# Optimization experiments

Hardware: AMD Instinct MI355X
Metric: run time of the kernel (lower is better)

The kernel has to match this reference:

```python
"""Hybrid streaming-encoder block: parallel RWKV-7 time mixing and DSA-style
indexer-selected sparse attention, merged by per-channel sigmoid gates.

Inputs:
  x : (BATCH, SEQ, D_MODEL) float32 residual stream
  c : (BATCH, D_MODEL) float32 per-sequence conditioning vector
  learned parameters stacked over DEPTH.
Output:
  (BATCH, SEQ, D_MODEL) float32

Per layer:
  shift, scale, gate = adaLN(c)
  h = RMSNorm(x) * (1 + scale) + shift
  p = h @ W_in   (one combined projection, columns partitioned among branches)
  y_a = RWKV7(p_a) * silu(g_a) @ W_a_out
  y_b = DSA(p_b)   * silu(g_b) @ W_b_out
  m = sigmoid(p_ga) * y_a + sigmoid(p_gb) * y_b
  x = x + gate * (m @ W_o)
All mixing is chunk-causal with CHUNK = 64.
"""
import jax, jax.numpy as jnp
from jax import lax

D_MODEL = 1024
BATCH = 1
SEQ = 16384
DEPTH = 1

CHUNK = 64
HEAD_DIM = 64
RWKV_HEADS = 8
D_RWKV = RWKV_HEADS * HEAD_DIM
DECAY_LORA = 64
ICLR_LORA = 64
DECAY_SCALE = 0.606531
GN_EPS = 64e-5
ATT_HEADS = 8
D_ATT = ATT_HEADS * HEAD_DIM
IDX_HEADS = 8
IDX_DIM = 64
TOPK_MAX = 256
Q_BLOCK = 128
NORM_EPS = 1e-6

N_RWKV_COLS = 3 * D_RWKV + DECAY_LORA + ICLR_LORA + D_RWKV
N_DSA_COLS = 3 * D_ATT + D_ATT + IDX_HEADS * IDX_DIM + IDX_DIM + IDX_HEADS
N_MERGE_COLS = 2 * D_MODEL
N_IN = N_RWKV_COLS + N_DSA_COLS + N_MERGE_COLS
RWKV_SPLITS = (D_RWKV, 2 * D_RWKV, 3 * D_RWKV, 3 * D_RWKV + DECAY_LORA,
               3 * D_RWKV + DECAY_LORA + ICLR_LORA)
DSA_SPLITS = (D_ATT, 2 * D_ATT, 3 * D_ATT, 4 * D_ATT,
              4 * D_ATT + IDX_HEADS * IDX_DIM,
              4 * D_ATT + IDX_HEADS * IDX_DIM + IDX_DIM)


def rms_norm(x, g, eps=NORM_EPS):
    xf = x.astype(jnp.float32)
    y = xf * lax.rsqrt(jnp.mean(xf * xf, axis=-1, keepdims=True) + eps)
    return (y * g.astype(jnp.float32)).astype(x.dtype)


def rwkv7_time_mix(pa, mu, w0, w_up, a0, a_up, k_k, k_a, r_k, gn_w, gn_b):
    """pa: (B, S, N_RWKV_COLS) projected columns. Returns y (B,S,D_RWKV), gate path (B,S,D_RWKV)."""
    B, S, _ = pa.shape
    prev = jnp.pad(pa, ((0, 0), (1, 0), (0, 0)))[:, :S]
    pa = pa + mu * (prev - pa)
    r, k, v, wd, ad, g = jnp.split(pa, RWKV_SPLITS, axis=-1)
    w = jnp.exp(-DECAY_SCALE * jax.nn.sigmoid((w0 + jnp.tanh(wd) @ w_up).astype(jnp.float32)))
    a = jax.nn.sigmoid((a0 + ad @ a_up).astype(jnp.float32))
    kk = (k * k_k).astype(jnp.float32).reshape(B, S, RWKV_HEADS, HEAD_DIM)
    kk = kk / jnp.maximum(jnp.linalg.norm(kk, axis=-1, keepdims=True), 1e-12)
    k = (k * (1.0 + (a - 1.0) * k_a)).astype(jnp.float32)
    hs = lambda t: t.astype(jnp.float32).reshape(B, S, RWKV_HEADS, HEAD_DIM)
    r_h, w_h, k_h, v_h, a_h = hs(r), hs(w), hs(k), hs(v), hs(a)
    b_h = kk * a_h
    tm = lambda t: jnp.moveaxis(t, 1, 0)

    def step(state, inp):
        r_t, w_t, k_t, v_t, nkk_t, b_t = inp
        sa = jnp.einsum('bhvk,bhk->bhv', state, nkk_t)
        state = (state * w_t[:, :, None, :]
                 + sa[..., None] * b_t[:, :, None, :]
                 + v_t[..., None] * k_t[:, :, None, :])
        y_t = jnp.einsum('bhvk,bhk->bhv', state, r_t)
        return state, y_t

    s0 = jnp.zeros((B, RWKV_HEADS, HEAD_DIM, HEAD_DIM), jnp.float32)
    _, y = lax.scan(step, s0, (tm(r_h), tm(w_h), tm(k_h), tm(v_h), tm(-kk), tm(b_h)))
    y = jnp.moveaxis(y, 0, 1)
    mean = jnp.mean(y, axis=-1, keepdims=True)
    var = jnp.mean(jnp.square(y - mean), axis=-1, keepdims=True)
    y = (y - mean) * lax.rsqrt(var + GN_EPS)
    y = y * gn_w.reshape(RWKV_HEADS, HEAD_DIM) + gn_b.reshape(RWKV_HEADS, HEAD_DIM)
    bonus = jnp.sum(r_h * k_h * r_k.astype(jnp.float32), axis=-1, keepdims=True) * v_h
    y = (y + bonus).reshape(B, S, D_RWKV).astype(pa.dtype)
    return y, g


def dsa_sparse_attention(q, k, v, iq, ik, iw):
    """q,k,v: (B,S,H,hd) (q,k already RMS-normalised); iq: (B,S,IDX_HEADS,IDX_DIM);
    ik: (B,S,IDX_DIM); iw: (B,S,IDX_HEADS). Returns (B,S,H,hd)."""
    B, S, H, Dh = q.shape
    topk = min(TOPK_MAX, S // 4)
    nb = S // Q_BLOCK
    key_chunk = jnp.arange(S) // CHUNK
    ik32 = ik.astype(jnp.float32)
    iw32 = iw.astype(jnp.float32) * (IDX_HEADS ** -0.5)
    blocks = lambda t: jnp.moveaxis(t.reshape((B, nb, Q_BLOCK) + t.shape[2:]), 1, 0)
    q_pos = jnp.arange(S).reshape(nb, Q_BLOCK)
    scale = HEAD_DIM ** -0.5

    def block_fn(args):
        qb, iqb, iwb, pos = args
        q_chunk = pos // CHUNK
        sc = jnp.einsum('bqhd,bsd->bqhs', iqb.astype(jnp.float32), ik32) * (IDX_DIM ** -0.5)
        idx_score = jnp.einsum('bqhs,bqh->bqs', jax.nn.relu(sc), iwb)
        adm = key_chunk[None, :] <= q_chunk[:, None]
        idx_score = jnp.where(adm[None], idx_score, -jnp.inf)
        _, sel = lax.top_k(idx_score, topk)
        valid = (sel // CHUNK) <= q_chunk[None, :, None]
        k_sel = jax.vmap(lambda kb, ib: kb[ib])(k, sel)
        v_sel = jax.vmap(lambda vb, ib: vb[ib])(v, sel)
        logits = jnp.einsum('bqhd,bqkhd->bqhk', qb.astype(jnp.float32),
                            k_sel.astype(jnp.float32)) * scale
        logits = jnp.where(valid[:, :, None, :], logits, -jnp.inf)
        p = jax.nn.softmax(logits, axis=-1)
        return jnp.einsum('bqhk,bqkhd->bqhd', p, v_sel.astype(jnp.float32)).astype(q.dtype)

    out = lax.map(block_fn, (blocks(q), blocks(iq), blocks(iw32), q_pos))
    return jnp.moveaxis(out, 0, 1).reshape(B, S, H, Dh)


def hybrid_layer(x, c, norm_w, w_ada, b_ada, w_in, mu, w0, w_up, a0, a_up, k_k, k_a,
                 r_k, gn_w, gn_b, q_gain, k_gain, w_a_out, w_b_out, w_o):
    B, S, D = x.shape
    mod = jax.nn.silu(c) @ w_ada + b_ada
    shift, scale, gate = jnp.split(mod, 3, axis=-1)
    h = rms_norm(x, norm_w) * (1.0 + scale[:, None, :]) + shift[:, None, :]
    p = h @ w_in
    pa = p[..., :N_RWKV_COLS]
    pb = p[..., N_RWKV_COLS:N_RWKV_COLS + N_DSA_COLS]
    pg = p[..., N_RWKV_COLS + N_DSA_COLS:]
    ya, ga = rwkv7_time_mix(pa, mu, w0, w_up, a0, a_up, k_k, k_a, r_k, gn_w, gn_b)
    ya = (ya * jax.nn.silu(ga)) @ w_a_out
    q, k, v, gb, iq, ik, iw = jnp.split(pb, DSA_SPLITS, axis=-1)
    heads = lambda t: t.reshape(B, S, ATT_HEADS, HEAD_DIM)
    q = rms_norm(heads(q), q_gain)
    k = rms_norm(heads(k), k_gain)
    v = heads(v)
    iq = iq.reshape(B, S, IDX_HEADS, IDX_DIM)
    yb = dsa_sparse_attention(q, k, v, iq, ik, iw).reshape(B, S, D_ATT)
    yb = (yb * jax.nn.silu(gb)) @ w_b_out
    gm_a, gm_b = jnp.split(pg, 2, axis=-1)
    merged = jax.nn.sigmoid(gm_a) * ya + jax.nn.sigmoid(gm_b) * yb
    out = merged @ w_o
    return x + gate[:, None, :] * out


def setup_inputs(seed: int = 0) -> dict:
    key = jax.random.key(seed)
    ks = jax.random.split(key, 24)
    nrm = lambda k, shape, s: jax.random.normal(k, shape, jnp.float32) * s
    L = DEPTH
    return {
        "x": nrm(ks[0], (BATCH, SEQ, D_MODEL), 1.0),
        "c": nrm(ks[1], (BATCH, D_MODEL), 1.0),
        "norm_w": 1.0 + nrm(ks[2], (L, D_MODEL), 0.02),
        "w_ada": nrm(ks[3], (L, D_MODEL, 3 * D_MODEL), 0.5 * D_MODEL ** -0.5),
        "b_ada": nrm(ks[4], (L, 3 * D_MODEL), 0.02),
        "w_in": nrm(ks[5], (L, D_MODEL, N_IN), D_MODEL ** -0.5),
        "mu": jax.random.uniform(ks[6], (L, N_RWKV_COLS), jnp.float32),
        "w0": nrm(ks[7], (L, D_RWKV), 0.5),
        "w_up": nrm(ks[8], (L, DECAY_LORA, D_RWKV), 0.5 * DECAY_LORA ** -0.5),
        "a0": nrm(ks[9], (L, D_RWKV), 0.1),
        "a_up": nrm(ks[10], (L, ICLR_LORA, D_RWKV), 0.5 * ICLR_LORA ** -0.5),
        "k_k": 0.85 + nrm(ks[11], (L, D_RWKV), 0.05),
        "k_a": 1.0 + nrm(ks[12], (L, D_RWKV), 0.05),
        "r_k": nrm(ks[13], (L, RWKV_HEADS, HEAD_DIM), 0.1),
        "gn_w": 1.0 + nrm(ks[14], (L, D_RWKV), 0.02),
        "gn_b": nrm(ks[15], (L, D_RWKV), 0.02),
        "q_gain": 1.0 + nrm(ks[16], (L, HEAD_DIM), 0.02),
        "k_gain": 1.0 + nrm(ks[17], (L, HEAD_DIM), 0.02),
        "w_a_out": nrm(ks[18], (L, D_RWKV, D_MODEL), D_RWKV ** -0.5),
        "w_b_out": nrm(ks[19], (L, D_ATT, D_MODEL), D_ATT ** -0.5),
        "w_o": nrm(ks[20], (L, D_MODEL, D_MODEL), D_MODEL ** -0.5),
    }


def reference(x, c, norm_w, w_ada, b_ada, w_in, mu, w0, w_up, a0, a_up, k_k, k_a,
              r_k, gn_w, gn_b, q_gain, k_gain, w_a_out, w_b_out, w_o):
    for l in range(DEPTH):
        x = hybrid_layer(x, c, norm_w[l], w_ada[l], b_ada[l], w_in[l], mu[l], w0[l],
                         w_up[l], a0[l], a_up[l], k_k[l], k_k[l] * 0.0 + k_a[l] if False else k_a[l],
                         r_k[l], gn_w[l], gn_b[l], q_gain[l], k_gain[l],
                         w_a_out[l], w_b_out[l], w_o[l])
    return x
```

## Files before the change

### kernel.hip

```cpp
#include <hip/hip_runtime.h>
#include <stdint.h>
#include <stdio.h>

typedef unsigned short bf16_t;
typedef short bf16x8 __attribute__((ext_vector_type(8)));
typedef float f32x16 __attribute__((ext_vector_type(16)));
typedef float f32x4 __attribute__((ext_vector_type(4)));
typedef float f32x2 __attribute__((ext_vector_type(2)));
typedef unsigned u32x4 __attribute__((ext_vector_type(4)));
typedef unsigned u32x2 __attribute__((ext_vector_type(2)));

#ifndef N_LAUNCHES
#define N_LAUNCHES 7
#endif

constexpr int M_TOK = 16384, DM = 1024;
constexpr int NW = 6912;
constexpr int NP = 4864;
constexpr int NTHR = 512;
constexpr int LDS_BYTES = 160 * 1024;
constexpr int C_R = 0, C_K = 512, C_V = 1024, C_WD = 1536, C_AD = 1600, C_G = 1664;
constexpr int C_Q = 2176, C_AK = 2688, C_AV = 3200, C_GB = 3712, C_IQ = 4224, C_IK = 4736, C_IW = 4800;
constexpr size_t WS_CTL = 0, WS_MOD = 16384, WS_WTIN = 32768;
constexpr size_t WS_WTA = WS_WTIN + (size_t)NW * 1024 * 2;
// ... 11 lines not shown
constexpr size_t WS_END = WS_GL + 2048 * 64 * 4;
constexpr size_t WS_RM = WS_H;
constexpr size_t WS_RC = WS_H + (size_t)2048 * 8192;
static_assert(WS_END <= 268435456ull, "workspace");

struct Args {
    const float *x, *c, *norm_w, *w_ada, *b_ada, *w_in, *mu, *w0, *w_up, *a0, *a_up, *k_k, *k_a, *r_k, *gn_w, *gn_b, *q_gain, *k_gain, *w_a_out, *w_b_out, *w_o;
    float* out; unsigned char* ws; int ph_lo, ph_hi;
};

__device__ __forceinline__ float bf2f(unsigned short b) { return __uint_as_float(((unsigned)b) << 16); }
typedef __bf16 bf16x2_t __attribute__((ext_vector_type(2)));
__device__ __forceinline__ unsigned short f2bf(float f) { return __builtin_bit_cast(unsigned short, (__bf16)f); }
__device__ __forceinline__ unsigned pack2(float lo, float hi) { bf16x2_t v; v.x = (__bf16)lo; v.y = (__bf16)hi; return __builtin_bit_cast(unsigned, v); }
__device__ __forceinline__ float lo2f(unsigned w) { return __uint_as_float(w << 16); }
__device__ __forceinline__ float hi2f(unsigned w) { return __uint_as_float(w & 0xffff0000u); }
__device__ __forceinline__ float sigmoidf_(float x) { return 1.f / (1.f + __expf(-x)); }
__device__ __forceinline__ float tanhf_(float x) { return 1.f - 2.f * __builtin_amdgcn_rcpf(1.f + __expf(2.f * x)); }
__device__ __forceinline__ float wave_sum(float v) {
#pragma unroll
    for (int o = 32; o > 0; o >>= 1) v += __shfl_xor(v, o);
    return v;
}
template <int CTRL, int RM, int BM>
__device__ __forceinline__ unsigned dppu(unsigned v) { return (unsigned)__builtin_amdgcn_update_dpp(0, (int)v, CTRL, RM, BM, false); }
template <int CTRL>
__device__ __forceinline__ float dppf(float v) { return __int_as_float(__builtin_amdgcn_update_dpp(0, __float_as_int(v), CTRL, 0xf, 0xf, false)); }
__device__ __forceinline__ float sum4_dpp(float v) { v += dppf<0xB1>(v); v += dppf<0x4E>(v); return v; }
__device__ __forceinline__ float sum8_dpp(float v) { v += dppf<0xB1>(v); v += dppf<0x4E>(v); v += dppf<0x141>(v); return v; }
__device__ __forceinline__ unsigned wave_incl_scan_dpp(unsigned v) {
    unsigned s = v + dppu<0x111, 0xf, 0xf>(v);
    s += dppu<0x112, 0xf, 0xf>(v);
    s += dppu<0x113, 0xf, 0xf>(v);
    s += dppu<0x114, 0xf, 0xe>(s);
    s += dppu<0x118, 0xf, 0xc>(s);
    s += dppu<0x142, 0xa, 0xf>(s);
    s += dppu<0x143, 0xc, 0xf>(s);
    return s;
}
__device__ __forceinline__ unsigned wave_or_dpp(unsigned v) {
    v |= dppu<0xB1, 0xf, 0xf>(v); v |= dppu<0x4E, 0xf, 0xf>(v);
    v |= dppu<0x114, 0xf, 0xf>(v); v |= dppu<0x118, 0xf, 0xf>(v);
    v |= dppu<0x142, 0xa, 0xf>(v); v |= dppu<0x143, 0xc, 0xf>(v);
    return (unsigned)__builtin_amdgcn_readlane((int)v, 63);
}
__device__ __forceinline__ unsigned f2key(float f) { unsigned u = __float_as_uint(f); return (u & 0x80000000u) ? ~u : (u | 0x80000000u); }
__device__ __forceinline__ void wave_lds_sync() { __builtin_amdgcn_wave_barrier(); asm volatile("s_waitcnt lgkmcnt(0)" ::: "memory"); __builtin_amdgcn_wave_barrier(); }

template <int MODE>
__device__ __forceinline__ void convert_weightT(const float* __restrict__ src, int K, int Nsrc, bf16_t* __restrict__ dst, int Ndst, float* tile, int wg, int nwg) {
    const int ntn = Ndst / 64, ntk = K / 64;
    int tid_ = threadIdx.x; asm volatile("" : "+v"(tid_)); const int tid = tid_;
    for (int it = wg; it < ntn * ntk; it += nwg) {
        const int tn = it % ntn, tk = it / ntn;
        const int n0 = tn * 64, k0 = tk * 64;
        __syncthreads();
        {
            const int nn = tid & 63, kk0 = tid >> 6;
            const int np = n0 + nn, g = np >> 6, rho = np & 63;
            const int c = (MODE == 2) ? np : ((g << 6) + 16 * ((rho >> 2) & 3) + 4 * (rho >> 4) + (rho & 3));
            int sc = c;
            if (MODE == 1) sc = (c < 4808) ? c : ((c < 4864) ? -1 : c - 56);
#pragma unroll
            for (int i8 = 0; i8 < 8; ++i8) {
                const int kk = kk0 + 8 * i8;
                float v = (sc >= 0) ? src[(size_t)(k0 + kk) * Nsrc + sc] : 0.f;
                tile[kk * 65 + nn] = v;
            }
        }
        __syncthreads();
        {
            const int wn = tid >> 3, kq = tid & 7;
            u32x4 o;
            o.x = pack2(tile[(8 * kq + 0) * 65 + wn], tile[(8 * kq + 1) * 65 + wn]);
            o.y = pack2(tile[(8 * kq + 2) * 65 + wn], tile[(8 * kq + 3) * 65 + wn]);
            o.z = pack2(tile[(8 * kq + 4) * 65 + wn], tile[(8 * kq + 5) * 65 + wn]);
            o.w = pack2(tile[(8 * kq + 6) * 65 + wn], tile[(8 * kq + 7) * 65 + wn]);
            *(u32x4*)(dst + (size_t)(n0 + wn) * K + k0 + 8 * kq) = o;
        }
    }
}

__device__ __forceinline__ void convert_weightF(const float* __restrict__ src, int K, int Nsrc, bf16_t* __restrict__ dst, int Ndst, float* tile, int wg, int nwg) {
    const int ntn = Ndst / 64, ntk = K / 64, KS = K / 16;
    int tid_ = threadIdx.x; asm volatile("" : "+v"(tid_)); const int tid = tid_;
    for (int it = wg; it < ntn * ntk; it += nwg) {
        const int tn = it % ntn, tk = it / ntn;
        const int n0 = tn * 64, k0 = tk * 64;
        __syncthreads();
        {
            const int nn = tid & 63, kk0 = tid >> 6;
            const int np = n0 + nn, g = np >> 5, rho = np & 31;
            const int c = (g << 5) + 16 * ((rho >> 2) & 1) + (rho & 3) + 4 * (rho >> 3);
#pragma unroll
            for (int i8 = 0; i8 < 8; ++i8) { const int kk = kk0 + 8 * i8; tile[kk * 65 + nn] = src[(size_t)(k0 + kk) * Nsrc + c]; }
        }
        __syncthreads();
        {
            const int ln = tid & 63, blk = tid >> 6, Rl = blk >> 2, ksl = blk & 3;
            const int nn = 32 * Rl + (ln & 31), kb = 16 * ksl + 8 * (ln >> 5);
            u32x4 o;
            o.x = pack2(tile[(kb + 0) * 65 + nn], tile[(kb + 1) * 65 + nn]); o.y = pack2(tile[(kb + 2) * 65 + nn], tile[(kb + 3) * 65 + nn]);
            o.z = pack2(tile[(kb + 4) * 65 + nn], tile[(kb + 5) * 65 + nn]); o.w = pack2(tile[(kb + 6) * 65 + nn], tile[(kb + 7) * 65 + nn]);
            *(u32x4*)(dst + ((size_t)((n0 / 32 + Rl) * KS + k0 / 16 + ksl) * 64 + ln) * 8) = o;
        }
    }
}

__device__ __forceinline__ void phase_ada(const Args& a, float* lds, int wg, int nwg) {
    int tid_ = threadIdx.x; asm volatile("" : "+v"(tid_)); const int tid = tid_, lane = tid & 63, wave = tid >> 6;
    float* mod = (float*)(a.ws + WS_MOD);
    __syncthreads();
    for (int i = tid; i < 1024; i += NTHR) { float v = a.c[i]; lds[i] = v / (1.f + expf(-v)); }
    __syncthreads();
    for (int cg = wg; cg < 256; cg += nwg) {
        const int j0 = cg * 12;
        float acc[12];
#pragma unroll
        for (int j = 0; j < 12; ++j) acc[j] = 0.f;
        for (int k = tid; k < 1024; k += NTHR) {
            const float s = lds[k];
            const float* row = a.w_ada + (size_t)k * 3072 + j0;
            const f32x4 v0 = *(const f32x4*)row, v1 = *(const f32x4*)(row + 4), v2 = *(const f32x4*)(row + 8);
            acc[0] += s * v0.x; acc[1] += s * v0.y; acc[2] += s * v0.z; acc[3] += s * v0.w;
            acc[4] += s * v1.x; acc[5] += s * v1.y; acc[6] += s * v1.z; acc[7] += s * v1.w;
            acc[8] += s * v2.x; acc[9] += s * v2.y; acc[10] += s * v2.z; acc[11] += s * v2.w;
        }
#pragma unroll
        for (int j = 0; j < 12; ++j) acc[j] = wave_sum(acc[j]);
        if (lane == 0) {
#pragma unroll
            for (int j = 0; j < 12; ++j) lds[1024 + wave * 12 + j] = acc[j];
        }
        __syncthreads();
        if (tid < 12) {
            float s = a.b_ada[j0 + tid];
#pragma unroll
            for (int w = 0; w < 8; ++w) s += lds[1024 + w * 12 + tid];
            mod[j0 + tid] = s;
        }
        __syncthreads();
    }
}

__device__ __forceinline__ void phase_h(const Args& a, int wg, int nwg) {
    int tid_ = threadIdx.x; asm volatile("" : "+v"(tid_)); const int tid = tid_, lane = tid & 63, wave = tid >> 6;
    const float* mod = (const float*)(a.ws + WS_MOD);
    bf16_t* H = (bf16_t*)(a.ws + WS_H);
    f32x4 nw[4], sc1[4], sh[4];
#pragma unroll
    for (int i = 0; i < 4; ++i) {
        const int col = 256 * i + 4 * lane;
        nw[i] = *(const f32x4*)(a.norm_w + col);
        sh[i] = *(const f32x4*)(mod + col);
        sc1[i] = *(const f32x4*)(mod + 1024 + col);
        sc1[i] = sc1[i] + 1.0f;
    }
    for (int row = wg * 8 + wave; row < M_TOK; row += nwg * 8) {
        f32x4 v[4]; float ss = 0.f;
#pragma unroll
        for (int i = 0; i < 4; ++i) {
            v[i] = *(const f32x4*)(a.x + (size_t)row * 1024 + 256 * i + 4 * lane);
            ss += v[i].x * v[i].x + v[i].y * v[i].y + v[i].z * v[i].z + v[i].w * v[i].w;
        }
        ss = wave_sum(ss);
        const float rstd = rsqrtf(ss * (1.f / 1024.f) + 1e-6f);
#pragma unroll
        for (int i = 0; i < 4; ++i) {
            const f32x4 y = v[i] * rstd * nw[i];
            const f32x4 hv = y * sc1[i] + sh[i];
            u32x2 o; o.x = pack2(hv.x, hv.y); o.y = pack2(hv.z, hv.w);
            *(u32x2*)(H + (size_t)row * 1024 + 256 * i + 4 * lane) = o;
        }
    }
}

__device__ __forceinline__ f32x16 zero16() { f32x16 z;
#pragma unroll
    for (int r = 0; r < 16; ++r) z[r] = 0.f;
    return z; }
__device__ __forceinline__ int swz128(int row, int kc) { return row * 128 + ((kc ^ ((row >> 1) & 7)) << 4); }

__device__ __forceinline__ void phase_gemm1(const Args& a, unsigned char* lds, int wg, int nwg) {
    const bf16_t* Wt = (const bf16_t*)(a.ws + WS_WTIN);
    const bf16_t* H = (const bf16_t*)(a.ws + WS_H);
    bf16_t* P = (bf16_t*)(a.ws + WS_P);
    bf16_t* G = (bf16_t*)a.out;
// ... 855 lines not shown
                unsigned total;
                unsigned pos = wave_excl_scan(kc, lane, total);
                float sv[TK_NE]; unsigned iv[TK_NE];
#pragma unroll
                for (int i = 0; i < TK_NE; ++i) { const unsigned j = TK_NE * lane + i; sv[i] = cs[qi * TK_CAP + j]; iv[i] = (unsigned)ci[qi * TK_CAP + j]; }
                wave_lds_sync();
#pragma unroll
                for (int i = 0; i < TK_NE; ++i) {
                    const bool keep = valid[i] && u[i] >= thr;
                    const int slot = keep ? (qi * TK_CAP + (int)pos) : (32 * TK_CAP + lane);
                    cs[slot] = sv[i]; ci[slot] = (unsigned short)iv[i];
                    pos += keep ? 1u : 0u;
                }
                wave_lds_sync();
                if (hi == hq) {
                    const float tf = thr ? __uint_as_float((thr & 0x80000000u) ? (thr & 0x7fffffffu) : ~thr) : -INFINITY;
                    if (rd) { taus[1] = tf; cnt[1] = total; } else { taus[0] = tf; cnt[0] = total; }
                }
            }
            pass = 1;
            continue;
        }
        if (pass == 1) {
            if (cnt[0] < 256u || cnt[1] < 256u) flag[4] = 1u;
            __syncthreads();
            if (flag[4] == 0u) break;
            pass = 2;
            continue;
        }
        break;
        }
#pragma unroll 1
        for (int qq = 0; qq < 4; ++qq) {
            const int rd = qq >> 1, hq = qq & 1;
            const unsigned cq = __builtin_amdgcn_readlane(rd ? cnt[1] : cnt[0], 32 * hq);
            const int qi = 4 * wave + qq;
            unsigned u[TK_NE]; bool valid[TK_NE]; unsigned iv[TK_NE];
#pragma unroll
            for (int i = 0; i < TK_NE; ++i) {
                const unsigned j = TK_NE * lane + i;
                valid[i] = j < cq;
                u[i] = f2key(cs[qi * TK_CAP + j]);
                iv[i] = (unsigned)ci[qi * TK_CAP + j];
            }
            const SelOut so = wave_select<true>(u, valid, cq, hist, lane, 256u, 0u);
            const unsigned need = 256u - so.cgt;
            unsigned ge = 0u, gg = 0u;
#pragma unroll
            for (int i = 0; i < TK_NE; ++i) { ge += (valid[i] && u[i] == so.thr) ? 1u : 0u; gg += (valid[i] && u[i] > so.thr) ? 1u : 0u; }
            unsigned tot;
            const unsigned ebase = wave_excl_scan(ge, lane, tot);
            const unsigned etake = ebase >= need ? 0u : ((need - ebase) < ge ? (need - ebase) : ge);
            unsigned pos = wave_excl_scan(gg + etake, lane, tot);
            unsigned er = ebase;
            unsigned short* dst = slots + qq * 256;
#pragma unroll
            for (int i = 0; i < TK_NE; ++i) {
                const bool gt = valid[i] && u[i] > so.thr, eq = valid[i] && u[i] == so.thr;
                const bool take = gt || (eq && er < need);
                if (take && pos < 256u) dst[pos] = (unsigned short)iv[i];
                pos += take ? 1u : 0u; er += eq ? 1u : 0u;
            }
        }
        }
        wave_lds_sync();
        asm volatile("" : "+v"(tid_));
#pragma unroll 1
        for (int qq = 0; qq < 4; ++qq) attn_query(P, a.ws + WS_KV, YB, t0 + 4 * wave + qq, n < 256 ? n : 256, slots + qq * 256, rw, tid_ & 63);
    }
}

__device__ __forceinline__ int swzrow(int row, int chunk, int rowbytes) { return row * rowbytes + ((chunk ^ (row & 15)) << 4); }

__device__ __forceinline__ void phase_out(const Args& a, unsigned char* lds, int wg, int nwg) {
    const bf16_t* YA = (const bf16_t*)(a.ws + WS_YA);
    const bf16_t* YB = (const bf16_t*)(a.ws + WS_YB);
    const bf16_t* WfA = (const bf16_t*)(a.ws + WS_WTA);
    const bf16_t* WfB = (const bf16_t*)(a.ws + WS_WTB);
    const bf16_t* WfO = (const bf16_t*)(a.ws + WS_WTO);
    bf16_t* P = (bf16_t*)(a.ws + WS_P);
    const bf16_t* G = (const bf16_t*)a.out;
    const float* gate = (const float*)(a.ws + WS_MOD) + 2048;
    unsigned char* sYA = lds; unsigned char* sYB = lds + 65536; unsigned char* sM = lds;
    int tid_ = threadIdx.x; asm volatile("" : "+v"(tid_)); const int tid = tid_, lane = tid & 63, l31 = lane & 31, hi = lane >> 5;
    const int wave = __builtin_amdgcn_readfirstlane((int)(threadIdx.x >> 6));
    for (int tile = wg; tile < 256; tile += nwg) {
        const int m0 = tile * 64;
        __syncthreads();
#pragma unroll
        for (int i = 0; i < 8; ++i) {
            const int cid = tid + 512 * i, row = cid >> 6, ch = cid & 63;
            *(u32x4*)(sYA + swzrow(row, ch, 1024)) = *(const u32x4*)(YA + (size_t)(m0 + row) * 512 + ch * 8);
            *(u32x4*)(sYB + swzrow(row, ch, 1024)) = *(const u32x4*)(YB + (size_t)(m0 + row) * 512 + ch * 8);
        }
        __syncthreads();
#pragma unroll 1
        for (int half = 0; half < 2; ++half) {
            f32x16 ca[2][2], cb[2][2];
#pragma unroll
            for (int rt = 0; rt < 2; ++rt)
#pragma unroll
                for (int tt = 0; tt < 2; ++tt) { ca[rt][tt] = zero16(); cb[rt][tt] = zero16(); }
            const int R0 = 4 * wave + 2 * half;
            const bf16_t* pa = WfA + (size_t)R0 * 32 * 64 * 8;
            const bf16_t* pb = WfB + (size_t)R0 * 32 * 64 * 8;
            const unsigned lane16 = (unsigned)lane * 16u;
            bf16x8 sA[4], sB[4], sC[4], sD[4];
#define WAB_LOAD(dst, ksv) do { _Pragma("unroll") for (int rt = 0; rt < 2; ++rt) { \
                const bf16_t* p1_ = pa + ((size_t)rt * 32 + (ksv)) * 512; const bf16_t* p2_ = pb + ((size_t)rt * 32 + (ksv)) * 512; \
                asm volatile("global_load_dwordx4 %0, %1, %2" : "=v"(dst[rt]) : "v"(lane16), "s"(p1_) : "memory"); \
                asm volatile("global_load_dwordx4 %0, %1, %2" : "=v"(dst[2 + rt]) : "v"(lane16), "s"(p2_) : "memory"); } } while (0)
#define WAB_WAIT(dst) asm volatile("s_waitcnt vmcnt(12)" : "+v"(dst[0]), "+v"(dst[1]), "+v"(dst[2]), "+v"(dst[3]) :: "memory")
#define WAB_STEP(w_, ksv) do { bf16x8 by[2], bb[2]; \
                _Pragma("unroll") for (int tt = 0; tt < 2; ++tt) { by[tt] = *(const bf16x8*)(sYA + swzrow(32 * tt + l31, 2 * (ksv) + hi, 1024)); bb[tt] = *(const bf16x8*)(sYB + swzrow(32 * tt + l31, 2 * (ksv) + hi, 1024)); } \
                _Pragma("unroll") for (int rt = 0; rt < 2; ++rt) _Pragma("unroll") for (int tt = 0; tt < 2; ++tt) { \
                    ca[rt][tt] = __builtin_amdgcn_mfma_f32_32x32x16_bf16(w_[rt], by[tt], ca[rt][tt], 0, 0, 0); \
                    cb[rt][tt] = __builtin_amdgcn_mfma_f32_32x32x16_bf16(w_[2 + rt], bb[tt], cb[rt][tt], 0, 0, 0); } } while (0)
            asm volatile("s_waitcnt vmcnt(0)" ::: "memory");
            WAB_LOAD(sA, 0); WAB_LOAD(sB, 1); WAB_LOAD(sC, 2);
#pragma unroll 1
            for (int ks = 0; ks < 32; ks += 4) {
                WAB_LOAD(sD, ks + 3);                        WAB_WAIT(sA); WAB_STEP(sA, ks);
                WAB_LOAD(sA, (ks + 4 < 32) ? ks + 4 : 31);   WAB_WAIT(sB); WAB_STEP(sB, ks + 1);
                WAB_LOAD(sB, (ks + 5 < 32) ? ks + 5 : 31);   WAB_WAIT(sC); WAB_STEP(sC, ks + 2);
                WAB_LOAD(sC, (ks + 6 < 32) ? ks + 6 : 31);   WAB_WAIT(sD); WAB_STEP(sD, ks + 3);
            }
            asm volatile("s_waitcnt vmcnt(0)" : "+v"(sA[0]), "+v"(sA[1]), "+v"(sA[2]), "+v"(sA[3]), "+v"(sB[0]), "+v"(sB[1]), "+v"(sB[2]), "+v"(sB[3]),
                                                "+v"(sC[0]), "+v"(sC[1]), "+v"(sC[2]), "+v"(sC[3]) :: "memory");
#undef WAB_LOAD
#undef WAB_WAIT
#undef WAB_STEP
#pragma unroll
            for (int rt = 0; rt < 2; ++rt)
#pragma unroll
                for (int tt = 0; tt < 2; ++tt) {
                    const int n = 32 * (R0 + rt) + 16 * hi, m = m0 + 32 * tt + l31;
                    const u32x4 ga0 = *(const u32x4*)(G + (size_t)m * 2048 + n), ga1 = *(const u32x4*)(G + (size_t)m * 2048 + n + 8);
                    const u32x4 gb0 = *(const u32x4*)(G + (size_t)m * 2048 + 1024 + n), gb1 = *(const u32x4*)(G + (size_t)m * 2048 + 1024 + n + 8);
                    const unsigned gaw[8] = {ga0.x, ga0.y, ga0.z, ga0.w, ga1.x, ga1.y, ga1.z, ga1.w};
                    const unsigned gbw[8] = {gb0.x, gb0.y, gb0.z, gb0.w, gb1.x, gb1.y, gb1.z, gb1.w};
                    unsigned mw[8];
#pragma unroll
                    for (int p = 0; p < 8; ++p) {
                        const float v0 = lo2f(gaw[p]) * ca[rt][tt][2 * p] + lo2f(gbw[p]) * cb[rt][tt][2 * p];
                        const float v1 = hi2f(gaw[p]) * ca[rt][tt][2 * p + 1] + hi2f(gbw[p]) * cb[rt][tt][2 * p + 1];
                        mw[p] = pack2(v0, v1);
                    }
                    bf16_t* dst = P + (size_t)m * NP + C_Q + n;
                    *(u32x4*)dst = (u32x4){mw[0], mw[1], mw[2], mw[3]};
                    *(u32x4*)(dst + 8) = (u32x4){mw[4], mw[5], mw[6], mw[7]};
                }
        }
        asm volatile("s_waitcnt vmcnt(0)" ::: "memory");
        __syncthreads();
        int tidb_ = threadIdx.x; asm volatile("" : "+v"(tidb_)); const int tid = tidb_, lane = tid & 63, l31 = lane & 31, hi = lane >> 5;
#pragma unroll
        for (int i = 0; i < 16; ++i) {
            const int cid = tid + 512 * i, row = cid >> 7, ch = cid & 127;
            *(u32x4*)(sM + swzrow(row, ch, 2048)) = *(const u32x4*)(P + (size_t)(m0 + row) * NP + C_Q + ch * 8);
        }
        __syncthreads();
        {
            f32x16 acc[4][2];
#pragma unroll
            for (int rt = 0; rt < 4; ++rt)
#pragma unroll
                for (int tt = 0; tt < 2; ++tt) acc[rt][tt] = zero16();
            const bf16_t* po = WfO + (size_t)(4 * wave) * 64 * 64 * 8;
            const unsigned lane16 = (unsigned)lane * 16u;
            bf16x8 wA[4], wB[4], wC[4], wD[4];
#define WO_LOAD(dst, ksv) do { _Pragma("unroll") for (int rt = 0; rt < 4; ++rt) { const bf16_t* p_ = po + ((size_t)rt * 64 + (ksv)) * 512; \
                asm volatile("global_load_dwordx4 %0, %1, %2" : "=v"(dst[rt]) : "v"(lane16), "s"(p_) : "memory"); } } while (0)
#define WO_WAIT(dst) asm volatile("s_waitcnt vmcnt(12)" : "+v"(dst[0]), "+v"(dst[1]), "+v"(dst[2]), "+v"(dst[3]) :: "memory")
#define WO_STEP(w_, ksv) do { bf16x8 bm[2]; _Pragma("unroll") for (int tt = 0; tt < 2; ++tt) bm[tt] = *(const bf16x8*)(sM + swzrow(32 * tt + l31, 2 * (ksv) + hi, 2048)); \
                _Pragma("unroll") for (int rt = 0; rt < 4; ++rt) _Pragma("unroll") for (int tt = 0; tt < 2; ++tt) \
                    acc[rt][tt] = __builtin_amdgcn_mfma_f32_32x32x16_bf16(w_[rt], bm[tt], acc[rt][tt], 0, 0, 0); } while (0)
            asm volatile("s_waitcnt vmcnt(0)" ::: "memory");
            WO_LOAD(wA, 0); WO_LOAD(wB, 1); WO_LOAD(wC, 2);
#pragma unroll 1
            for (int ks = 0; ks < 64; ks += 4) {
                WO_LOAD(wD, ks + 3);                        WO_WAIT(wA); WO_STEP(wA, ks);
                WO_LOAD(wA, (ks + 4 < 64) ? ks + 4 : 63);   WO_WAIT(wB); WO_STEP(wB, ks + 1);
                WO_LOAD(wB, (ks + 5 < 64) ? ks + 5 : 63);   WO_WAIT(wC); WO_STEP(wC, ks + 2);
                WO_LOAD(wC, (ks + 6 < 64) ? ks + 6 : 63);   WO_WAIT(wD); WO_STEP(wD, ks + 3);
            }
            asm volatile("s_waitcnt vmcnt(0)" : "+v"(wA[0]), "+v"(wA[1]), "+v"(wA[2]), "+v"(wA[3]), "+v"(wB[0]), "+v"(wB[1]), "+v"(wB[2]), "+v"(wB[3]),
                                                "+v"(wC[0]), "+v"(wC[1]), "+v"(wC[2]), "+v"(wC[3]) :: "memory");
#undef WO_LOAD
#undef WO_WAIT
#undef WO_STEP
#pragma unroll
            for (int rt = 0; rt < 4; ++rt)
#pragma unroll
                for (int tt = 0; tt < 2; ++tt) {
                    const int n = 128 * wave + 32 * rt + 16 * hi, m = m0 + 32 * tt + l31;
#pragma unroll
                    for (int r4 = 0; r4 < 4; ++r4) {
                        const f32x4 xv = *(const f32x4*)(a.x + (size_t)m * 1024 + n + 4 * r4);
                        const f32x4 gv = *(const f32x4*)(gate + n + 4 * r4);
                        f32x4 o;
                        o.x = xv.x + gv.x * acc[rt][tt][4 * r4 + 0]; o.y = xv.y + gv.y * acc[rt][tt][4 * r4 + 1];
                        o.z = xv.z + gv.z * acc[rt][tt][4 * r4 + 2]; o.w = xv.w + gv.w * acc[rt][tt][4 * r4 + 3];
                        *(f32x4*)(a.out + (size_t)m * 1024 + n + 4 * r4) = o;
                    }
                }
        }
    }
}

#define XB_TMO      128
#define XB_XCNT(j)  (256  + 64 * (j))
#define XB_XSUB(j)  (1280 + 64 * (j))
#define XB_XGEN(j)  (2304 + 64 * (j))
#define XB_TOP      3328
#define XB_TOPGEN   3392
#define XCD_BAR_WORDS 3456
#define XB_SPIN_CAP (1u << 22)
__device__ __forceinline__ unsigned xb_ld(unsigned* p)              { return __hip_atomic_load(p, __ATOMIC_RELAXED, __HIP_MEMORY_SCOPE_AGENT); }
__device__ __forceinline__ unsigned xb_add(unsigned* p, unsigned v) { return __hip_atomic_fetch_add(p, v, __ATOMIC_RELAXED, __HIP_MEMORY_SCOPE_AGENT); }
__device__ __forceinline__ unsigned xb_xcc_id() { return (unsigned)__builtin_amdgcn_s_getreg((3 << 11) | 20) & 0xFu; }
#define XB_SPIN(cond, bar) do { unsigned _sp = 0; while (cond) { __builtin_amdgcn_s_sleep(1); \
    if ((++_sp & 255u) == 0u) { if (xb_ld(&(bar)[XB_TMO])) break; if (_sp > XB_SPIN_CAP) { atomicAdd(&(bar)[XB_TMO], 1u); break; } } } } while (0)
__device__ __forceinline__ void xcd_barrier_post(unsigned* bar) {
    if (threadIdx.x == 0) (void)xb_add(&bar[XB_XCNT(xb_xcc_id())], 1u);
}
__device__ __forceinline__ void xcd_barrier_complete(unsigned* bar, unsigned x, unsigned& nloc, unsigned& nx) {
    const unsigned G = gridDim.x * gridDim.y * gridDim.z;
    unsigned sum, cnt, mine, sp = 0u;
    for (;;) {
        sum = 0u; cnt = 0u; mine = 0u;
#pragma unroll
        for (unsigned j = 0; j < 16; ++j) { const unsigned c = xb_ld(&bar[XB_XCNT(j)]); sum += c; cnt += (c > 0u) ? 1u : 0u; mine = (j == x) ? c : mine; }
        if (sum == G) break;
        __builtin_amdgcn_s_sleep(1);
        if ((++sp & 255u) == 0u) { if (xb_ld(&bar[XB_TMO])) break; if (sp > XB_SPIN_CAP) { atomicAdd(&bar[XB_TMO], 1u); break; } }
    }
    nloc = mine > 0u ? mine : 1u; nx = cnt > 0u ? cnt : 1u;
}
__device__ __forceinline__ void xcd_barrier(unsigned* bar) {
    asm volatile("s_waitcnt vmcnt(0)" ::: "memory");
    __syncthreads();
    if (threadIdx.x == 0) {
        __builtin_amdgcn_s_waitcnt(0);
        struct { unsigned x; } b; b.x = xb_xcc_id();
        unsigned* slot = bar + XCD_BAR_WORDS + 2 * blockIdx.x;
        unsigned nloc = xb_ld(slot), nx = xb_ld(slot + 1);
        if (nloc == 0u) { xcd_barrier_complete(bar, b.x, nloc, nx); __hip_atomic_store(slot, nloc, __ATOMIC_RELAXED, __HIP_MEMORY_SCOPE_AGENT); __hip_atomic_store(slot + 1, nx, __ATOMIC_RELAXED, __HIP_MEMORY_SCOPE_AGENT); }
        const unsigned old = xb_add(&bar[XB_XSUB(b.x)], 1u);
        const unsigned gen = old / nloc;
        if (old + 1u == (gen + 1u) * nloc) {
            __builtin_amdgcn_fence(__ATOMIC_RELEASE, "agent");
            asm volatile("s_waitcnt vmcnt(0)" ::: "memory");
            const unsigned og = xb_add(&bar[XB_TOP], 1u);
            const unsigned tg = og / nx;
            if (og + 1u == (tg + 1u) * nx) xb_add(&bar[XB_TOPGEN], 1u);
            else XB_SPIN(xb_ld(&bar[XB_TOPGEN]) == tg, bar);
            __builtin_amdgcn_fence(__ATOMIC_ACQUIRE, "agent");
            xb_add(&bar[XB_XGEN(b.x)], 1u);
            asm volatile("s_waitcnt vmcnt(0)" ::: "memory");
        } else {
            XB_SPIN(xb_ld(&bar[XB_XGEN(b.x)]) == gen, bar);
            __builtin_amdgcn_fence(__ATOMIC_ACQUIRE, "agent");
            asm volatile("s_waitcnt vmcnt(0)" ::: "memory");
        }
    }
    __syncthreads();
}

#define DECL_LDS extern __shared__ __attribute__((aligned(16))) unsigned char lds[]
__global__ void __launch_bounds__(NTHR) mk_fwd(Args a) {
    DECL_LDS;
    const int wg = blockIdx.x, nwg = gridDim.x;
    unsigned* bar = (unsigned*)(a.ws + WS_CTL);
    xcd_barrier_post(bar);
    convert_weightT<1>(a.w_in, 1024, 6856, (bf16_t*)(a.ws + WS_WTIN), NW, (float*)lds, wg, nwg);
    convert_weightF(a.w_a_out, 512, 1024, (bf16_t*)(a.ws + WS_WTA), 1024, (float*)lds, wg, nwg);
    convert_weightF(a.w_b_out, 512, 1024, (bf16_t*)(a.ws + WS_WTB), 1024, (float*)lds, wg, nwg);
    convert_weightF(a.w_o, 1024, 1024, (bf16_t*)(a.ws + WS_WTO), 1024, (float*)lds, wg, nwg);
    convert_weightT<2>(a.w_up, 64, 512, (bf16_t*)(a.ws + WS_WUPT), 512, (float*)lds, wg, nwg);
    convert_weightT<2>(a.a_up, 64, 512, (bf16_t*)(a.ws + WS_AUPT), 512, (float*)lds, wg, nwg);
    phase_ada(a, (float*)lds, wg, nwg);
    xcd_barrier(bar);
    phase_h(a, wg, nwg);
    xcd_barrier(bar);
    phase_gemm1(a, lds, wg, nwg);
// ... 32 lines not shown
```

Measured before the change: 1.270 ms.

## Switch output-phase GEMMs to 16x16x32 MFMA with matching weight layout

```diff
diff --git a/kernel.hip b/kernel.hip
--- a/kernel.hip
+++ b/kernel.hip
@@ -117,7 +117,7 @@
 }
 
 __device__ __forceinline__ void convert_weightF(const float* __restrict__ src, int K, int Nsrc, bf16_t* __restrict__ dst, int Ndst, float* tile, int wg, int nwg) {
-    const int ntn = Ndst / 64, ntk = K / 64, KS = K / 16;
+    const int ntn = Ndst / 64, ntk = K / 64, KS = K / 32;
     int tid_ = threadIdx.x; asm volatile("" : "+v"(tid_)); const int tid = tid_;
     for (int it = wg; it < ntn * ntk; it += nwg) {
         const int tn = it % ntn, tk = it / ntn;
@@ -125,19 +125,19 @@
         __syncthreads();
         {
             const int nn = tid & 63, kk0 = tid >> 6;
-            const int np = n0 + nn, g = np >> 5, rho = np & 31;
-            const int c = (g << 5) + 16 * ((rho >> 2) & 1) + (rho & 3) + 4 * (rho >> 3);
+            const int rho = nn;
+            const int c = n0 + 16 * ((rho >> 2) & 3) + 4 * (rho >> 4) + (rho & 3);
 #pragma unroll
             for (int i8 = 0; i8 < 8; ++i8) { const int kk = kk0 + 8 * i8; tile[kk * 65 + nn] = src[(size_t)(k0 + kk) * Nsrc + c]; }
         }
         __syncthreads();
         {
-            const int ln = tid & 63, blk = tid >> 6, Rl = blk >> 2, ksl = blk & 3;
-            const int nn = 32 * Rl + (ln & 31), kb = 16 * ksl + 8 * (ln >> 5);
+            const int ln = tid & 63, blk = tid >> 6, Rl = blk >> 1, ksl = blk & 1;
+            const int nn = 16 * Rl + (ln & 15), kb = 32 * ksl + 8 * (ln >> 4);
             u32x4 o;
             o.x = pack2(tile[(kb + 0) * 65 + nn], tile[(kb + 1) * 65 + nn]); o.y = pack2(tile[(kb + 2) * 65 + nn], tile[(kb + 3) * 65 + nn]);
             o.z = pack2(tile[(kb + 4) * 65 + nn], tile[(kb + 5) * 65 + nn]); o.w = pack2(tile[(kb + 6) * 65 + nn], tile[(kb + 7) * 65 + nn]);
-            *(u32x4*)(dst + ((size_t)((n0 / 32 + Rl) * KS + k0 / 16 + ksl) * 64 + ln) * 8) = o;
+            *(u32x4*)(dst + ((size_t)((n0 / 16 + Rl) * KS + k0 / 32 + ksl) * 64 + ln) * 8) = o;
         }
     }
 }
@@ -1159,9 +1159,10 @@
     const bf16_t* G = (const bf16_t*)a.out;
     const float* gate = (const float*)(a.ws + WS_MOD) + 2048;
     unsigned char* sYA = lds; unsigned char* sYB = lds + 65536; unsigned char* sM = lds;
-    int tid_ = threadIdx.x; asm volatile("" : "+v"(tid_)); const int tid = tid_, lane = tid & 63, l31 = lane & 31, hi = lane >> 5;
+    int tid_ = threadIdx.x;
     const int wave = __builtin_amdgcn_readfirstlane((int)(threadIdx.x >> 6));
     for (int tile = wg; tile < 256; tile += nwg) {
+        asm volatile("" : "+v"(tid_)); const int tid = tid_, lane = tid & 63;
         const int m0 = tile * 64;
         __syncthreads();
 #pragma unroll
@@ -1171,113 +1172,107 @@
             *(u32x4*)(sYB + swzrow(row, ch, 1024)) = *(const u32x4*)(YB + (size_t)(m0 + row) * 512 + ch * 8);
         }
         __syncthreads();
+        const int l15 = lane & 15, q4 = lane >> 4;
 #pragma unroll 1
         for (int half = 0; half < 2; ++half) {
-            f32x16 ca[2][2], cb[2][2];
-#pragma unroll
-            for (int rt = 0; rt < 2; ++rt)
-#pragma unroll
-                for (int tt = 0; tt < 2; ++tt) { ca[rt][tt] = zero16(); cb[rt][tt] = zero16(); }
-            const int R0 = 4 * wave + 2 * half;
-            const bf16_t* pa = WfA + (size_t)R0 * 32 * 64 * 8;
-            const bf16_t* pb = WfB + (size_t)R0 * 32 * 64 * 8;
+            f32x4 ca[4][4], cb[4][4];
+#pragma unroll
+            for (int rt = 0; rt < 4; ++rt)
+#pragma unroll
+                for (int tt = 0; tt < 4; ++tt) { ca[rt][tt] = (f32x4){0.f, 0.f, 0.f, 0.f}; cb[rt][tt] = (f32x4){0.f, 0.f, 0.f, 0.f}; }
+            const int R0 = 8 * wave + 4 * half;
+            const bf16_t* pa = WfA + (size_t)R0 * 16 * 64 * 8;
+            const bf16_t* pb = WfB + (size_t)R0 * 16 * 64 * 8;
             const unsigned lane16 = (unsigned)lane * 16u;
-            bf16x8 sA[4], sB[4], sC[4], sD[4];
-#define WAB_LOAD(dst, ksv) do { _Pragma("unroll") for (int rt = 0; rt < 2; ++rt) { \
-                const bf16_t* p1_ = pa + ((size_t)rt * 32 + (ksv)) * 512; const bf16_t* p2_ = pb + ((size_t)rt * 32 + (ksv)) * 512; \
+            bf16x8 sA[8], sB[8];
+#define WAB_LOAD(dst, ksv) do { _Pragma("unroll") for (int rt = 0; rt < 4; ++rt) { \
+                const bf16_t* p1_ = pa + ((size_t)rt * 16 + (ksv)) * 512; const bf16_t* p2_ = pb + ((size_t)rt * 16 + (ksv)) * 512; \
                 asm volatile("global_load_dwordx4 %0, %1, %2" : "=v"(dst[rt]) : "v"(lane16), "s"(p1_) : "memory"); \
-                asm volatile("global_load_dwordx4 %0, %1, %2" : "=v"(dst[2 + rt]) : "v"(lane16), "s"(p2_) : "memory"); } } while (0)
-#define WAB_WAIT(dst) asm volatile("s_waitcnt vmcnt(12)" : "+v"(dst[0]), "+v"(dst[1]), "+v"(dst[2]), "+v"(dst[3]) :: "memory")
-#define WAB_STEP(w_, ksv) do { bf16x8 by[2], bb[2]; \
-                _Pragma("unroll") for (int tt = 0; tt < 2; ++tt) { by[tt] = *(const bf16x8*)(sYA + swzrow(32 * tt + l31, 2 * (ksv) + hi, 1024)); bb[tt] = *(const bf16x8*)(sYB + swzrow(32 * tt + l31, 2 * (ksv) + hi, 1024)); } \
-                _Pragma("unroll") for (int rt = 0; rt < 2; ++rt) _Pragma("unroll") for (int tt = 0; tt < 2; ++tt) { \
-                    ca[rt][tt] = __builtin_amdgcn_mfma_f32_32x32x16_bf16(w_[rt], by[tt], ca[rt][tt], 0, 0, 0); \
-                    cb[rt][tt] = __builtin_amdgcn_mfma_f32_32x32x16_bf16(w_[2 + rt], bb[tt], cb[rt][tt], 0, 0, 0); } } while (0)
+                asm volatile("global_load_dwordx4 %0, %1, %2" : "=v"(dst[4 + rt]) : "v"(lane16), "s"(p2_) : "memory"); } } while (0)
+#define WAB_WAIT(dst) asm volatile("s_waitcnt vmcnt(8)" : "+v"(dst[0]), "+v"(dst[1]), "+v"(dst[2]), "+v"(dst[3]), "+v"(dst[4]), "+v"(dst[5]), "+v"(dst[6]), "+v"(dst[7]) :: "memory")
+#define WAB_STEP(w_, ksv) do { _Pragma("unroll") for (int th = 0; th < 2; ++th) { bf16x8 by[2], bb[2]; \
+                _Pragma("unroll") for (int t2 = 0; t2 < 2; ++t2) { by[t2] = *(const bf16x8*)(sYA + swzrow(16 * (2 * th + t2) + l15, 4 * (ksv) + q4, 1024)); bb[t2] = *(const bf16x8*)(sYB + swzrow(16 * (2 * th + t2) + l15, 4 * (ksv) + q4, 1024)); } \
+                _Pragma("unroll") for (int rt = 0; rt < 4; ++rt) _Pragma("unroll") for (int t2 = 0; t2 < 2; ++t2) { \
+                    ca[rt][2 * th + t2] = __builtin_amdgcn_mfma_f32_16x16x32_bf16(w_[rt], by[t2], ca[rt][2 * th + t2], 0, 0, 0); \
+                    cb[rt][2 * th + t2] = __builtin_amdgcn_mfma_f32_16x16x32_bf16(w_[4 + rt], bb[t2], cb[rt][2 * th + t2], 0, 0, 0); } } } while (0)
             asm volatile("s_waitcnt vmcnt(0)" ::: "memory");
-            WAB_LOAD(sA, 0); WAB_LOAD(sB, 1); WAB_LOAD(sC, 2);
+            WAB_LOAD(sA, 0);
 #pragma unroll 1
-            for (int ks = 0; ks < 32; ks += 4) {
-                WAB_LOAD(sD, ks + 3);                        WAB_WAIT(sA); WAB_STEP(sA, ks);
-                WAB_LOAD(sA, (ks + 4 < 32) ? ks + 4 : 31);   WAB_WAIT(sB); WAB_STEP(sB, ks + 1);
-                WAB_LOAD(sB, (ks + 5 < 32) ? ks + 5 : 31);   WAB_WAIT(sC); WAB_STEP(sC, ks + 2);
-                WAB_LOAD(sC, (ks + 6 < 32) ? ks + 6 : 31);   WAB_WAIT(sD); WAB_STEP(sD, ks + 3);
-            }
-            asm volatile("s_waitcnt vmcnt(0)" : "+v"(sA[0]), "+v"(sA[1]), "+v"(sA[2]), "+v"(sA[3]), "+v"(sB[0]), "+v"(sB[1]), "+v"(sB[2]), "+v"(sB[3]),
-                                                "+v"(sC[0]), "+v"(sC[1]), "+v"(sC[2]), "+v"(sC[3]) :: "memory");
+            for (int ks = 0; ks < 16; ks += 2) {
+                WAB_LOAD(sB, ks + 1);                        WAB_WAIT(sA); WAB_STEP(sA, ks);
+                WAB_LOAD(sA, (ks + 2 < 16) ? ks + 2 : 15);   WAB_WAIT(sB); WAB_STEP(sB, ks + 1);
+            }
+            asm volatile("s_waitcnt vmcnt(0)" : "+v"(sA[0]), "+v"(sA[1]), "+v"(sA[2]), "+v"(sA[3]), "+v"(sA[4]), "+v"(sA[5]), "+v"(sA[6]), "+v"(sA[7]) :: "memory");
 #undef WAB_LOAD
 #undef WAB_WAIT
 #undef WAB_STEP
 #pragma unroll
-            for (int rt = 0; rt < 2; ++rt)
-#pragma unroll
-                for (int tt = 0; tt < 2; ++tt) {
-                    const int n = 32 * (R0 + rt) + 16 * hi, m = m0 + 32 * tt + l31;
-                    const u32x4 ga0 = *(const u32x4*)(G + (size_t)m * 2048 + n), ga1 = *(const u32x4*)(G + (size_t)m * 2048 + n + 8);
-                    const u32x4 gb0 = *(const u32x4*)(G + (size_t)m * 2048 + 1024 + n), gb1 = *(const u32x4*)(G + (size_t)m * 2048 + 1024 + n + 8);
-                    const unsigned gaw[8] = {ga0.x, ga0.y, ga0.z, ga0.w, ga1.x, ga1.y, ga1.z, ga1.w};
-                    const unsigned gbw[8] = {gb0.x, gb0.y, gb0.z, gb0.w, gb1.x, gb1.y, gb1.z, gb1.w};
-                    unsigned mw[8];
-#pragma unroll
-                    for (int p = 0; p < 8; ++p) {
-                        const float v0 = lo2f(gaw[p]) * ca[rt][tt][2 * p] + lo2f(gbw[p]) * cb[rt][tt][2 * p];
-                        const float v1 = hi2f(gaw[p]) * ca[rt][tt][2 * p + 1] + hi2f(gbw[p]) * cb[rt][tt][2 * p + 1];
-                        mw[p] = pack2(v0, v1);
-                    }
-                    bf16_t* dst = P + (size_t)m * NP + C_Q + n;
-                    *(u32x4*)dst = (u32x4){mw[0], mw[1], mw[2], mw[3]};
-                    *(u32x4*)(dst + 8) = (u32x4){mw[4], mw[5], mw[6], mw[7]};
-                }
+            for (int tt = 0; tt < 4; ++tt) {
+                const int n = 128 * wave + 64 * half + 16 * q4, m = m0 + 16 * tt + l15;
+                const u32x4 ga0 = *(const u32x4*)(G + (size_t)m * 2048 + n), ga1 = *(const u32x4*)(G + (size_t)m * 2048 + n + 8);
+                const u32x4 gb0 = *(const u32x4*)(G + (size_t)m * 2048 + 1024 + n), gb1 = *(const u32x4*)(G + (size_t)m * 2048 + 1024 + n + 8);
+                const unsigned gaw[8] = {ga0.x, ga0.y, ga0.z, ga0.w, ga1.x, ga1.y, ga1.z, ga1.w};
+                const unsigned gbw[8] = {gb0.x, gb0.y, gb0.z, gb0.w, gb1.x, gb1.y, gb1.z, gb1.w};
+                unsigned mw[8];
+#pragma unroll
+                for (int p = 0; p < 8; ++p) {
+                    const float v0 = lo2f(gaw[p]) * ca[p >> 1][tt][2 * (p & 1)] + lo2f(gbw[p]) * cb[p >> 1][tt][2 * (p & 1)];
+                    const float v1 = hi2f(gaw[p]) * ca[p >> 1][tt][2 * (p & 1) + 1] + hi2f(gbw[p]) * cb[p >> 1][tt][2 * (p & 1) + 1];
+                    mw[p] = pack2(v0, v1);
+                }
+                bf16_t* dst = P + (size_t)m * NP + C_Q + n;
+                *(u32x4*)dst = (u32x4){mw[0], mw[1], mw[2], mw[3]};
+                *(u32x4*)(dst + 8) = (u32x4){mw[4], mw[5], mw[6], mw[7]};
+            }
         }
         asm volatile("s_waitcnt vmcnt(0)" ::: "memory");
         __syncthreads();
-        int tidb_ = threadIdx.x; asm volatile("" : "+v"(tidb_)); const int tid = tidb_, lane = tid & 63, l31 = lane & 31, hi = lane >> 5;
+        int tidb_ = threadIdx.x; asm volatile("" : "+v"(tidb_));
 #pragma unroll
         for (int i = 0; i < 16; ++i) {
-            const int cid = tid + 512 * i, row = cid >> 7, ch = cid & 127;
+            const int cid = tidb_ + 512 * i, row = cid >> 7, ch = cid & 127;
             *(u32x4*)(sM + swzrow(row, ch, 2048)) = *(const u32x4*)(P + (size_t)(m0 + row) * NP + C_Q + ch * 8);
         }
         __syncthreads();
         {
-            f32x16 acc[4][2];
-#pragma unroll
-            for (int rt = 0; rt < 4; ++rt)
-#pragma unroll
-                for (int tt = 0; tt < 2; ++tt) acc[rt][tt] = zero16();
-            const bf16_t* po = WfO + (size_t)(4 * wave) * 64 * 64 * 8;
+            const int lane = tidb_ & 63, l15 = lane & 15, q4 = lane >> 4;
+            f32x4 acc[8][4];
+#pragma unroll
+            for (int rt = 0; rt < 8; ++rt)
+#pragma unroll
+                for (int tt = 0; tt < 4; ++tt) acc[rt][tt] = (f32x4){0.f, 0.f, 0.f, 0.f};
+            const bf16_t* po = WfO + (size_t)(8 * wave) * 32 * 64 * 8;
             const unsigned lane16 = (unsigned)lane * 16u;
-            bf16x8 wA[4], wB[4], wC[4], wD[4];
-#define WO_LOAD(dst, ksv) do { _Pragma("unroll") for (int rt = 0; rt < 4; ++rt) { const bf16_t* p_ = po + ((size_t)rt * 64 + (ksv)) * 512; \
+            bf16x8 wA[8], wB[8];
+#define WO_LOAD(dst, ksv) do { _Pragma("unroll") for (int rt = 0; rt < 8; ++rt) { const bf16_t* p_ = po + ((size_t)rt * 32 + (ksv)) * 512; \
                 asm volatile("global_load_dwordx4 %0, %1, %2" : "=v"(dst[rt]) : "v"(lane16), "s"(p_) : "memory"); } } while (0)
-#define WO_WAIT(dst) asm volatile("s_waitcnt vmcnt(12)" : "+v"(dst[0]), "+v"(dst[1]), "+v"(dst[2]), "+v"(dst[3]) :: "memory")
-#define WO_STEP(w_, ksv) do { bf16x8 bm[2]; _Pragma("unroll") for (int tt = 0; tt < 2; ++tt) bm[tt] = *(const bf16x8*)(sM + swzrow(32 * tt + l31, 2 * (ksv) + hi, 2048)); \
-                _Pragma("unroll") for (int rt = 0; rt < 4; ++rt) _Pragma("unroll") for (int tt = 0; tt < 2; ++tt) \
-                    acc[rt][tt] = __builtin_amdgcn_mfma_f32_32x32x16_bf16(w_[rt], bm[tt], acc[rt][tt], 0, 0, 0); } while (0)
+#define WO_WAIT(dst) asm volatile("s_waitcnt vmcnt(8)" : "+v"(dst[0]), "+v"(dst[1]), "+v"(dst[2]), "+v"(dst[3]), "+v"(dst[4]), "+v"(dst[5]), "+v"(dst[6]), "+v"(dst[7]) :: "memory")
+#define WO_STEP(w_, ksv) do { bf16x8 bm[4]; _Pragma("unroll") for (int tt = 0; tt < 4; ++tt) bm[tt] = *(const bf16x8*)(sM + swzrow(16 * tt + l15, 4 * (ksv) + q4, 2048)); \
+                _Pragma("unroll") for (int rt = 0; rt < 8; ++rt) _Pragma("unroll") for (int tt = 0; tt < 4; ++tt) \
+                    acc[rt][tt] = __builtin_amdgcn_mfma_f32_16x16x32_bf16(w_[rt], bm[tt], acc[rt][tt], 0, 0, 0); } while (0)
             asm volatile("s_waitcnt vmcnt(0)" ::: "memory");
-            WO_LOAD(wA, 0); WO_LOAD(wB, 1); WO_LOAD(wC, 2);
+            WO_LOAD(wA, 0);
 #pragma unroll 1
-            for (int ks = 0; ks < 64; ks += 4) {
-                WO_LOAD(wD, ks + 3);                        WO_WAIT(wA); WO_STEP(wA, ks);
-                WO_LOAD(wA, (ks + 4 < 64) ? ks + 4 : 63);   WO_WAIT(wB); WO_STEP(wB, ks + 1);
-                WO_LOAD(wB, (ks + 5 < 64) ? ks + 5 : 63);   WO_WAIT(wC); WO_STEP(wC, ks + 2);
-                WO_LOAD(wC, (ks + 6 < 64) ? ks + 6 : 63);   WO_WAIT(wD); WO_STEP(wD, ks + 3);
-            }
-            asm volatile("s_waitcnt vmcnt(0)" : "+v"(wA[0]), "+v"(wA[1]), "+v"(wA[2]), "+v"(wA[3]), "+v"(wB[0]), "+v"(wB[1]), "+v"(wB[2]), "+v"(wB[3]),
-                                                "+v"(wC[0]), "+v"(wC[1]), "+v"(wC[2]), "+v"(wC[3]) :: "memory");
+            for (int ks = 0; ks < 32; ks += 2) {
+                WO_LOAD(wB, ks + 1);                        WO_WAIT(wA); WO_STEP(wA, ks);
+                WO_LOAD(wA, (ks + 2 < 32) ? ks + 2 : 31);   WO_WAIT(wB); WO_STEP(wB, ks + 1);
+            }
+            asm volatile("s_waitcnt vmcnt(0)" : "+v"(wA[0]), "+v"(wA[1]), "+v"(wA[2]), "+v"(wA[3]), "+v"(wA[4]), "+v"(wA[5]), "+v"(wA[6]), "+v"(wA[7]) :: "memory");
 #undef WO_LOAD
 #undef WO_WAIT
 #undef WO_STEP
 #pragma unroll
-            for (int rt = 0; rt < 4; ++rt)
-#pragma unroll
-                for (int tt = 0; tt < 2; ++tt) {
-                    const int n = 128 * wave + 32 * rt + 16 * hi, m = m0 + 32 * tt + l31;
+            for (int g = 0; g < 2; ++g)
+#pragma unroll
+                for (int tt = 0; tt < 4; ++tt) {
+                    const int n = 128 * wave + 64 * g + 16 * q4, m = m0 + 16 * tt + l15;
 #pragma unroll
                     for (int r4 = 0; r4 < 4; ++r4) {
                         const f32x4 xv = *(const f32x4*)(a.x + (size_t)m * 1024 + n + 4 * r4);
                         const f32x4 gv = *(const f32x4*)(gate + n + 4 * r4);
+                        const f32x4 av = acc[4 * g + r4][tt];
                         f32x4 o;
-                        o.x = xv.x + gv.x * acc[rt][tt][4 * r4 + 0]; o.y = xv.y + gv.y * acc[rt][tt][4 * r4 + 1];
-                        o.z = xv.z + gv.z * acc[rt][tt][4 * r4 + 2]; o.w = xv.w + gv.w * acc[rt][tt][4 * r4 + 3];
+                        o.x = xv.x + gv.x * av.x; o.y = xv.y + gv.y * av.y; o.z = xv.z + gv.z * av.z; o.w = xv.w + gv.w * av.w;
                         *(f32x4*)(a.out + (size_t)m * 1024 + n + 4 * r4) = o;
                     }
                 }
```

New measurement: 1.253 ms. Within noise of the previous version (-1.4%).
